# Kernel optimization log

Hardware: AMD Instinct MI355X
Metric: run time of the kernel (lower is better)

## Reference

```python
"""Hybrid decoder block: parallel gated branches (Griffin-style merge) of a causal
multi-scale pooling mixer (PoolFormer style) and chunked gated linear attention (GLA),
with sandwich RMSNorm (Gemma-2 style) around both the mixing sub-layer and a SwiGLU FFN.

Input  x: (BATCH, SEQ, D_MODEL) float32
Output  : (BATCH, SEQ, D_MODEL) float32
"""
import jax, jax.numpy as jnp
from jax import lax
import numpy as np

D_MODEL = 2048
BATCH = 4
SEQ = 8192
DEPTH = 1

POOL_WINDOWS = (2, 4, 8, 16)
POOL_GROUPS = 4
POOL_WIDTH = D_MODEL // 2
POOL_GROUP_DIM = POOL_WIDTH // POOL_GROUPS
GLA_HEADS = 4
GLA_KEY_DIM = D_MODEL // 2
GLA_VALUE_DIM = D_MODEL
GLA_HEAD_K = GLA_KEY_DIM // GLA_HEADS
GLA_HEAD_V = GLA_VALUE_DIM // GLA_HEADS
GLA_GATE_RANK = 16
GLA_GATE_TAU = 16.0
GLA_CHUNK = 64
D_FF = -(-8 * D_MODEL // (3 * 256)) * 256
N_BRANCHES = 2
EPS = 1e-6
IN_SIZES = (POOL_WIDTH, GLA_KEY_DIM, GLA_KEY_DIM, GLA_VALUE_DIM, GLA_GATE_RANK, GLA_VALUE_DIM, N_BRANCHES * D_MODEL)
D_IN = sum(IN_SIZES)


def rms_norm(x, g):
    xf = x.astype(jnp.float32)
    y = xf * lax.rsqrt(jnp.mean(xf * xf, axis=-1, keepdims=True) + EPS)
    return (y * g.astype(jnp.float32)).astype(x.dtype)


def split_combined(z):
    idx = [int(i) for i in np.cumsum(IN_SIZES)[:-1]]
    return jnp.split(z, idx, axis=-1)


def pool_mixer(p, w_pool, pool_scale):
    """p: (B,T,POOL_WIDTH). Per group: trailing-window mean (window w) minus token,
    then per-group linear map and per-channel scale."""
    B, T, _ = p.shape
    pg = p.reshape(B, T, POOL_GROUPS, POOL_GROUP_DIM).astype(jnp.float32)
    cs = jnp.concatenate([jnp.zeros((B, 1, POOL_GROUPS, POOL_GROUP_DIM), jnp.float32),
                          jnp.cumsum(pg, axis=1)], axis=1)
    pos = jnp.arange(T)
    outs = []
    for g, w in enumerate(POOL_WINDOWS):
        c = cs[:, :, g]
        lo = jnp.maximum(pos + 1 - w, 0)
        win_sum = c[:, 1:] - jnp.take(c, lo, axis=1)
        count = (pos + 1 - lo).astype(jnp.float32)
        outs.append(win_sum / count[None, :, None] - pg[:, :, g])
    d = jnp.stack(outs, axis=2).astype(p.dtype)
    y = jnp.einsum('btgc,gcd->btgd', d, w_pool).reshape(B, T, POOL_WIDTH)
    return y * pool_scale


def gla_chunked(q, k, v, log_a):
    """q,k,log_a: (B,T,H,dk); v: (B,T,H,dv). Causal gated linear attention:
    S_t = diag(a_t) S_{t-1} + k_t^T v_t,  o_t = q_t S_t. Chunkwise form."""
    B, T, H, dk = q.shape
    dv = v.shape[-1]
    nC = T // GLA_CHUNK
    C = GLA_CHUNK

    def chunks(t):
        return t.astype(jnp.float32).reshape(B, nC, C, H, t.shape[-1]).transpose(1, 0, 3, 2, 4)

    qc = chunks(q) * (dk ** -0.5)
    kc, vc = chunks(k), chunks(v)
    Gc = jnp.cumsum(chunks(log_a), axis=3)
    mask = jnp.tril(jnp.ones((C, C), dtype=bool))

    def step(S, inp):
        qi, ki, vi, Gi = inp
        o_inter = jnp.einsum('bhik,bhkv->bhiv', qi * jnp.exp(Gi), S)
        diff = Gi[:, :, :, None, :] - Gi[:, :, None, :, :]
        decay = jnp.exp(jnp.where(mask[:, :, None], diff, -jnp.inf))
        A = jnp.einsum('bhik,bhjk,bhijk->bhij', qi, ki, decay)
        o_intra = jnp.einsum('bhij,bhjv->bhiv', A, vi)
        G_last = Gi[:, :, -1]
        k_dec = ki * jnp.exp(G_last[:, :, None] - Gi)
        S_new = jnp.exp(G_last)[..., None] * S + jnp.einsum('bhjk,bhjv->bhkv', k_dec, vi)
        return S_new, o_inter + o_intra

    S0 = jnp.zeros((B, H, dk, dv), jnp.float32)
    _, o = lax.scan(step, S0, (qc, kc, vc, Gc))
    return o.transpose(1, 0, 3, 2, 4).reshape(B, T, H, dv).astype(v.dtype)


def setup_inputs(seed: int = 0) -> dict:
    key = jax.random.key(seed)
    ks = jax.random.split(key, 20)
    f32 = jnp.float32
    L = DEPTH

    def nrm(k, shape, fan_in):
        return jax.random.normal(k, shape, f32) * (fan_in ** -0.5)

    def gain(k, shape):
        return 1.0 + 0.05 * jax.random.normal(k, shape, f32)

    return {
        "x": jax.random.normal(ks[0], (BATCH, SEQ, D_MODEL), f32),
        "norm_mix_pre": gain(ks[1], (L, D_MODEL)),
        "w_in": nrm(ks[2], (L, D_MODEL, D_IN), D_MODEL),
        "w_gate_up": nrm(ks[3], (L, GLA_GATE_RANK, GLA_KEY_DIM), GLA_GATE_RANK),
        "b_gate": 0.1 * jax.random.normal(ks[4], (L, GLA_KEY_DIM), f32),
        "w_pool": nrm(ks[5], (L, POOL_GROUPS, POOL_GROUP_DIM, POOL_GROUP_DIM), POOL_GROUP_DIM),
        "pool_scale": gain(ks[6], (L, POOL_WIDTH)),
        "gla_norm": gain(ks[7], (L, GLA_HEAD_V)),
        "w_branch_a": nrm(ks[8], (L, POOL_WIDTH, D_MODEL), POOL_WIDTH),
        "w_branch_b": nrm(ks[9], (L, GLA_VALUE_DIM, D_MODEL), GLA_VALUE_DIM),
        "b_branch_gates": 0.01 * jax.random.normal(ks[10], (L, N_BRANCHES, D_MODEL), f32),
        "w_out": nrm(ks[11], (L, D_MODEL, D_MODEL), D_MODEL),
        "norm_mix_post": gain(ks[12], (L, D_MODEL)),
        "norm_ffn_pre": gain(ks[13], (L, D_MODEL)),
        "w_ffn_gate": nrm(ks[14], (L, D_MODEL, D_FF), D_MODEL),
        "w_ffn_up": nrm(ks[15], (L, D_MODEL, D_FF), D_MODEL),
        "w_ffn_down": nrm(ks[16], (L, D_FF, D_MODEL), D_FF),
        "norm_ffn_post": gain(ks[17], (L, D_MODEL)),
    }


def reference(x, norm_mix_pre, w_in, w_gate_up, b_gate, w_pool, pool_scale, gla_norm,
              w_branch_a, w_branch_b, b_branch_gates, w_out, norm_mix_post,
              norm_ffn_pre, w_ffn_gate, w_ffn_up, w_ffn_down, norm_ffn_post):
    B, T, _ = x.shape
    for l in range(DEPTH):
        h = rms_norm(x, norm_mix_pre[l])
        z = h @ w_in[l]
        p, q, k, v, g_lr, r, gate_logits = split_combined(z)
        y_a = pool_mixer(p, w_pool[l], pool_scale[l]) @ w_branch_a[l]
        log_a = jax.nn.log_sigmoid((g_lr @ w_gate_up[l] + b_gate[l]).astype(jnp.float32)) / GLA_GATE_TAU
        o = gla_chunked(q.reshape(B, T, GLA_HEADS, GLA_HEAD_K),
                        k.reshape(B, T, GLA_HEADS, GLA_HEAD_K),
                        v.reshape(B, T, GLA_HEADS, GLA_HEAD_V),
                        log_a.reshape(B, T, GLA_HEADS, GLA_HEAD_K))
        o = rms_norm(o, gla_norm[l]).reshape(B, T, GLA_VALUE_DIM) * jax.nn.silu(r)
        y_b = o @ w_branch_b[l]
        gates = jax.nn.sigmoid(gate_logits.reshape(B, T, N_BRANCHES, D_MODEL) + b_branch_gates[l])
        mixed = (gates[:, :, 0] * y_a + gates[:, :, 1] * y_b) @ w_out[l]
        x = x + rms_norm(mixed, norm_mix_post[l])
        h = rms_norm(x, norm_ffn_pre[l])
        f = (jax.nn.silu(h @ w_ffn_gate[l]) * (h @ w_ffn_up[l])) @ w_ffn_down[l]
        x = x + rms_norm(f, norm_ffn_post[l])
    return x
```

## Files before the change

kernel.hip:

```cpp
#include <hip/hip_runtime.h>
#include <hip/hip_cooperative_groups.h>
#include <cstdio>
#include <cstdint>
namespace cg = cooperative_groups;

namespace pg8 {
#define PG8_LAS __attribute__((address_space(3)))
typedef unsigned short bf16_t;
typedef short bf16x8 __attribute__((ext_vector_type(8)));
typedef float f32x4 __attribute__((ext_vector_type(4)));
typedef unsigned u32x4 __attribute__((ext_vector_type(4)));
constexpr int BM = 256, BK = 64, HALF = 128, HTB = HALF * BK * 2  , STAGE_BYTES = 8 * HTB, NXCD = 8, WGM = 8;

__host__ __device__ __forceinline__ int lds_byte(int r, int c) { const int st = (r >> 4) * 2 + (c >> 5), rr = r & 15, cc = c & 31, ob = rr * 64 + cc * 2; return st * 1024 + (ob ^ (((ob >> 9) & 1) << 5)); }
__host__ __device__ __forceinline__ void stage_rc(int b, int& R, int& C) { const int st = b / 1024, sb = b % 1024, swz = sb ^ (((sb >> 9) & 1) << 5); R = (st >> 1) * 16 + swz / 64; C = (st & 1) * 32 + (swz % 64) / 2; }
__host__ __device__ __forceinline__ int perm32(int rho) { const int n = rho >> 4, i = rho & 15; return 8 * (i >> 2) + 4 * n + (i & 3); }

struct Unit { int pm, pn; };
struct Gemm { const bf16_t* A; const bf16_t* Bt; int lda, ldb, K; size_t apn; };
struct StaticOrder {
    int nM, nN, nwg, G, c;
    __host__ __device__ void init(int M, int N, int G_, int c_) { nM = M / BM; nN = N / BM; nwg = nM * nN; G = G_; c = c_; }
    __host__ __device__ bool next(int i, Unit& u) const {
        const long L = (long)i * G + c; if (L >= nwg) return false;
// ... 275 lines not shown
    __syncthreads();
    f32x4 gn[8];
#pragma unroll
    for (int j = 0; j < 8; ++j) gn[j] = *(const f32x4*)(a.in[1] + 256 * j + 4 * lane);
    bf16* XN = (bf16*)(ws + WS_XN); float* glr = (float*)(ws + WS_GLR);
    typedef float f32x2 __attribute__((ext_vector_type(2)));
    f32x4 na[8], nb[8];
    if (gw < M / 2) {
#pragma unroll
        for (int j = 0; j < 8; ++j) { na[j] = *(const f32x4*)(a.in[0] + (size_t)(2 * gw) * D + 256 * j + 4 * lane); nb[j] = *(const f32x4*)(a.in[0] + (size_t)(2 * gw + 1) * D + 256 * j + 4 * lane); }
    }
    const int hi = lane >> 5;
    for (int pr = gw; pr < M / 2; pr += NGW) {
        const size_t ra = 2 * (size_t)pr, rb = ra + 1;
        f32x2 xab[8][4]; float ssa = 0.f, ssb = 0.f;
#pragma unroll
        for (int j = 0; j < 8; ++j) {
            const f32x4 va = na[j], vb = nb[j];
            ssa += (va[0] * va[0] + va[1] * va[1]) + (va[2] * va[2] + va[3] * va[3]); ssb += (vb[0] * vb[0] + vb[1] * vb[1]) + (vb[2] * vb[2] + vb[3] * vb[3]);
#pragma unroll
            for (int i = 0; i < 4; ++i) xab[j][i] = (f32x2){va[i] * gn[j][i], vb[i] * gn[j][i]}; }
        { const int nx = (pr + NGW < M / 2) ? pr + NGW : pr;
#pragma unroll
          for (int j = 0; j < 8; ++j) { na[j] = *(const f32x4*)(a.in[0] + (size_t)(2 * nx) * D + 256 * j + 4 * lane); nb[j] = *(const f32x4*)(a.in[0] + (size_t)(2 * nx + 1) * D + 256 * j + 4 * lane); } }
        const float rsa = rsqrtf(wave_sum(ssa) * (1.f / D) + EPS), rsb = rsqrtf(wave_sum(ssb) * (1.f / D) + EPS);
#pragma unroll
        for (int j = 0; j < 8; ++j) { v2u wa, wb; wa.x = pk(xab[j][0].x * rsa, xab[j][1].x * rsa); wa.y = pk(xab[j][2].x * rsa, xab[j][3].x * rsa); wb.x = pk(xab[j][0].y * rsb, xab[j][1].y * rsb); wb.y = pk(xab[j][2].y * rsb, xab[j][3].y * rsb);
            *(v2u*)(XN + ra * D + 256 * j + 4 * lane) = wa; *(v2u*)(XN + rb * D + 256 * j + 4 * lane) = wb; }
        float v[16];
#pragma unroll
        for (int jj = 0; jj < 16; ++jj) { f32x2 s0 = {0.f, 0.f}, s1 = {0.f, 0.f};
#pragma unroll
            for (int j = 0; j < 8; ++j) { const f32x4 w = *(const LAS f32x4*)(wgt + jj * 2048 + 256 * j + 4 * lane);
                s0 = xab[j][0] * w[0] + s0; s1 = xab[j][1] * w[1] + s1; s0 = xab[j][2] * w[2] + s0; s1 = xab[j][3] * w[3] + s1; }
            s0 = s0 + s1;
            const float mine = hi ? s0.y : s0.x, send = hi ? s0.x : s0.y;
            v[jj] = mine + __shfl_xor(send, 32); }
#pragma unroll
        for (int st = 0; st < 4; ++st) { const int n = 8 >> st, msk = 16 >> st; const bool b = (lane & msk) != 0;
#pragma unroll
            for (int i = 0; i < n; ++i) { const float mine = b ? v[i + n] : v[i], send = b ? v[i] : v[i + n]; v[i] = mine + __shfl_xor(send, msk); } }
        v[0] += __shfl_xor(v[0], 1);
        if ((lane & 1) == 0) glr[(ra + hi) * 16 + ((lane >> 1) & 15)] = v[0] * (hi ? rsb : rsa);
    }
}

template <int W> __device__ __forceinline__ void pool_block(const bf16* P, bf16* Dd, int tblk, int c8) {
    const int t0 = tblk * 8, pos0 = t0 & (T - 1);
    constexpr int R = W + 7;
    v4u rows[R];
#pragma unroll
    for (int r = 0; r < R; ++r) { const int dt = r - (W - 1); const bool valid = (pos0 + dt) >= 0;
        rows[r] = valid ? *(const v4u*)(P + (size_t)(t0 + dt) * 1024 + c8 * 8) : (v4u){0u, 0u, 0u, 0u}; }
    float s[8];
#pragma unroll
    for (int i = 0; i < 8; ++i) s[i] = 0.f;
#pragma unroll
    for (int r = 0; r < W - 1; ++r) { float f[8]; unpack8(rows[r], f);
#pragma unroll
        for (int i = 0; i < 8; ++i) s[i] += f[i]; }
#pragma unroll
    for (int o = 0; o < 8; ++o) {
        float cur[8]; unpack8(rows[o + W - 1], cur);
#pragma unroll
        for (int i = 0; i < 8; ++i) s[i] += cur[i];
        const int cnt = (pos0 + o + 1 < W) ? pos0 + o + 1 : W; const float inv = __builtin_amdgcn_rcpf((float)cnt);
        float d[8];
#pragma unroll
        for (int i = 0; i < 8; ++i) d[i] = s[i] * inv - cur[i];
        *(v4u*)(Dd + (size_t)(t0 + o) * 1024 + c8 * 8) = pack8(d);
        float old[8]; unpack8(rows[o], old);
#pragma unroll
        for (int i = 0; i < 8; ++i) s[i] -= old[i];
    }
}
__device__ __forceinline__ void pool_diff(const bf16* P, bf16* Dd, int lane, int wave, int G) {
    const int gw = blockIdx.x * 8 + wave, NGW = G * 8;
    for (int wi = gw; wi < 4 * (M / 16); wi += NGW) {
        const int g = (wi + (wi >> 11)) & 3, tp = wi >> 2, tblk = 2 * tp + (lane >> 5), c8 = g * 32 + (lane & 31);
        if (g == 0) pool_block<2>(P, Dd, tblk, c8); else if (g == 1) pool_block<4>(P, Dd, tblk, c8); else if (g == 2) pool_block<8>(P, Dd, tblk, c8); else pool_block<16>(P, Dd, tblk, c8);
    }
}

__device__ __forceinline__ void gla_prepass(const Args& a, LAS unsigned char* lds, int tid, int lane, int wave, int G) {
    unsigned char* ws = a.ws;
    constexpr int QS = 0, KS = 33792, WU = 67584;
    const bf16* Q = (const bf16*)(ws + Z_Q); bf16* Qp = (bf16*)(ws + WS_QP); const bf16* Kb = (const bf16*)(ws + Z_K); bf16* KdT = (bf16*)(ws + WS_KDT);
    bf16* Amat = (bf16*)((unsigned char*)a.out + DO_AMAT); float* avec = (float*)((unsigned char*)a.out + DO_AVEC);
    const float* glr = (const float*)(ws + WS_GLR);
    const int l15 = lane & 15, g4 = lane >> 4;
    for (int it = blockIdx.x; it < 2048; it += G) {
        const int bh = it >> 7, c = it & 127, b = bh >> 2, h = bh & 3; const size_t t0 = (size_t)b * T + (size_t)c * 64;
        const size_t trow = t0 + lane; const int kc0 = h * 256 + 32 * wave;
        f32x4 gl[4];
#pragma unroll
        for (int i = 0; i < 4; ++i) gl[i] = *(const f32x4*)(glr + trow * 16 + 4 * i);
        v4u qv[4], kv[4];
#pragma unroll
        for (int i = 0; i < 4; ++i) { qv[i] = *(const v4u*)(Q + trow * 1024 + kc0 + 8 * i); kv[i] = *(const v4u*)(Kb + trow * 1024 + kc0 + 8 * i); }
        for (int e = tid; e < 17 * 64; e += 512) { const int jr = e >> 6, c4 = (e & 63) * 4;
            const f32x4 v = (jr < 16) ? *(const f32x4*)(a.in[3] + jr * 1024 + h * 256 + c4) : *(const f32x4*)(a.in[4] + h * 256 + c4);
            *(LAS f32x4*)(lds + WU + (jr * 256 + c4) * 4) = v; }
        __syncthreads();
        float Gc[32];
#pragma unroll
        for (int q8 = 0; q8 < 8; ++q8) {
            f32x4 z = *(const LAS f32x4*)(lds + WU + (16 * 256 + 32 * wave + 4 * q8) * 4);
#pragma unroll
            for (int jr = 0; jr < 16; ++jr) { const f32x4 w = *(const LAS f32x4*)(lds + WU + (jr * 256 + 32 * wave + 4 * q8) * 4); z = z + w * gl[jr >> 2][jr & 3]; }
#pragma unroll
            for (int i = 0; i < 4; ++i) { const float zz = z[i]; Gc[4 * q8 + i] = (fminf(zz, 0.f) - __logf(1.f + __expf(-fabsf(zz)))) * 0.0625f; }
        }
#pragma unroll
        for (int d = 1; d < 64; d <<= 1) {
#pragma unroll
            for (int cc = 0; cc < 32; ++cc) { const float up = __shfl_up(Gc[cc], d); Gc[cc] += (lane >= d) ? up : 0.f; } }
        float kd[32]; unsigned qpk[16], kpk[16];
#pragma unroll
        for (int i = 0; i < 4; ++i) { float qf[8], kf[8]; unpack8(qv[i], qf); unpack8(kv[i], kf);
#pragma unroll
            for (int e = 0; e < 8; ++e) { const int cc = 8 * i + e; const float Gv = Gc[cc], Gl = __shfl(Gv, 63);
                const float eg = __expf(Gv), ie = __expf(-Gv);
                qf[e] = qf[e] * eg; kd[cc] = kf[e] * __expf(Gl - Gv); kf[e] = kf[e] * ie;
                if (lane == 63) Gc[cc] = eg; }
            const v4u qo = pack8(qf), ko = pack8(kf);
            *(v4u*)(Qp + trow * 1024 + kc0 + 8 * i) = qo;
            *(LAS v4u*)(lds + QS + lane * 528 + (32 * wave + 8 * i) * 2) = qo; *(LAS v4u*)(lds + KS + lane * 528 + (32 * wave + 8 * i) * 2) = ko; }
        if (lane == 63) {
#pragma unroll
            for (int i = 0; i < 8; ++i) *(f32x4*)(avec + (size_t)it * 256 + 32 * wave + 4 * i) = (f32x4){Gc[4 * i], Gc[4 * i + 1], Gc[4 * i + 2], Gc[4 * i + 3]}; }
#pragma unroll
        for (int cc = 0; cc < 32; cc += 2) { const unsigned p2 = pk(kd[cc], kd[cc + 1]);
            KdT[((size_t)it * 256 + 32 * wave + cc) * 64 + lane] = (unsigned short)(p2 & 0xffffu); KdT[((size_t)it * 256 + 32 * wave + cc + 1) * 64 + lane] = (unsigned short)(p2 >> 16); }
        __syncthreads();
        const int jt = wave >> 1, it0 = 2 * (wave & 1);
        f32x4 c0 = {0.f, 0.f, 0.f, 0.f}, c1 = c0;
#pragma unroll
        for (int kk = 0; kk < 8; ++kk) {
            const bf16x8 av = *(const LAS bf16x8*)(lds + KS + (16 * jt + l15) * 528 + (32 * kk + 8 * g4) * 2);
            const bf16x8 b0 = *(const LAS bf16x8*)(lds + QS + (16 * it0 + l15) * 528 + (32 * kk + 8 * g4) * 2);
            const bf16x8 b1 = *(const LAS bf16x8*)(lds + QS + (16 * it0 + 16 + l15) * 528 + (32 * kk + 8 * g4) * 2);
            c0 = __builtin_amdgcn_mfma_f32_16x16x32_bf16(av, b0, c0, 0, 0, 0); c1 = __builtin_amdgcn_mfma_f32_16x16x32_bf16(av, b1, c1, 0, 0, 0); }
        { const int jb = 16 * jt + 4 * g4; const int i0 = 16 * it0 + l15, i1 = i0 + 16;
          v2u w0, w1;
          w0.x = pk(jb + 0 <= i0 ? c0[0] : 0.f, jb + 1 <= i0 ? c0[1] : 0.f); w0.y = pk(jb + 2 <= i0 ? c0[2] : 0.f, jb + 3 <= i0 ? c0[3] : 0.f);
          w1.x = pk(jb + 0 <= i1 ? c1[0] : 0.f, jb + 1 <= i1 ? c1[1] : 0.f); w1.y = pk(jb + 2 <= i1 ? c1[2] : 0.f, jb + 3 <= i1 ? c1[3] : 0.f);
          *(v2u*)(Amat + (size_t)it * 4096 + i0 * 64 + jb) = w0; *(v2u*)(Amat + (size_t)it * 4096 + i1 * 64 + jb) = w1; }
        __syncthreads();
    }
}

__device__ __forceinline__ void gla_seq(const Args& a, LAS unsigned char* lds, int tid, int lane, int wave, int G, int vc) {
    unsigned char* ws = a.ws;
    constexpr int QS = 0, KT = 33792, AS = 70656, VT = 79872, ST = 84480, AV = 101376;
    const bf16* Q = (const bf16*)(ws + WS_QP); const bf16* KdT = (const bf16*)(ws + WS_KDT); const bf16* V = (const bf16*)(ws + Z_V); bf16* Ob = (bf16*)((unsigned char*)a.out + DO_O);
    const bf16* Amat = (const bf16*)((unsigned char*)a.out + DO_AMAT); const float* avec = (const float*)((unsigned char*)a.out + DO_AVEC);
    const int l15 = lane & 15, g4 = lane >> 4;
    for (int it = vc; it < 256; it += G) {
        const int vi = (it & 7) * 32 + (it >> 3), bh = vi >> 4, vs = vi & 15, b = bh >> 2, h = bh & 3;
        const size_t tb = (size_t)b * T;
        const bf16* qbase = Q + tb * 1024 + h * 256;
        const bf16* ktbase = KdT + (size_t)bh * 128 * 16384;
        const bf16* abase = Amat + (size_t)bh * 128 * 4096;
        const float* avbase = avec + (size_t)bh * 128 * 256;
        const bf16* vbase = V + tb * 2048 + h * 512 + vs * 32; bf16* obase = Ob + tb * 2048 + h * 512 + vs * 32;
        for (int e = tid; e < 16896 / 4; e += 512) ((LAS unsigned*)(lds + ST))[e] = 0u;
        f32x4 sacc[2][2];
#pragma unroll
        for (int i = 0; i < 2; ++i)
#pragma unroll
            for (int j = 0; j < 2; ++j) sacc[i][j] = (f32x4){0.f, 0.f, 0.f, 0.f};
        v4u rq0[4], rk0[4], ra0, rq1[4], rk1[4], ra1; v2u rv0, rv1; f32x4 rav0 = {0.f, 0.f, 0.f, 0.f}, rav1 = rav0;
#define GLA_LOAD(cc, S) do { \
        _Pragma("unroll") for (int r = 0; r < 4; ++r) { const int e = tid + 512 * r; rq##S[r] = *(const v4u*)(qbase + (size_t)((cc) * 64 + (e >> 5)) * 1024 + (e & 31) * 8); } \
        _Pragma("unroll") for (int r = 0; r < 4; ++r) rk##S[r] = *(const v4u*)(ktbase + (size_t)(cc) * 16384 + (size_t)(tid + 512 * r) * 8); \
        ra##S = *(const v4u*)(abase + (size_t)(cc) * 4096 + tid * 8); \
        rv##S = *(const v2u*)(vbase + (size_t)((cc) * 64 + (tid >> 3)) * 2048 + (tid & 7) * 4); \
        rav##S = *(const f32x4*)(avbase + (cc) * 256 + (tid & 63) * 4); } while (0)
#define GLA_STEP(c, S) do { \
            _Pragma("unroll") for (int r = 0; r < 4; ++r) { const int e = tid + 512 * r; *(LAS v4u*)(lds + QS + (e >> 5) * 528 + (e & 31) * 16) = rq##S[r]; *(LAS v4u*)(lds + KT + (e >> 3) * 144 + (e & 7) * 16) = rk##S[r]; } \
            *(LAS v4u*)(lds + AS + (tid >> 3) * 144 + (tid & 7) * 16) = ra##S; \
            { LAS unsigned short* vt = (LAS unsigned short*)(lds + VT); const int j = tid >> 3, n0 = 4 * (tid & 7); \
              vt[(n0 + 0) * 72 + j] = (unsigned short)(rv##S.x & 0xffffu); vt[(n0 + 1) * 72 + j] = (unsigned short)(rv##S.x >> 16); \
              vt[(n0 + 2) * 72 + j] = (unsigned short)(rv##S.y & 0xffffu); vt[(n0 + 3) * 72 + j] = (unsigned short)(rv##S.y >> 16); } \
            if (tid < 64) *(LAS f32x4*)(lds + AV + tid * 16) = rav##S; \
            BAR_LDS(); \
            GLA_LOAD(((c) + 2 < NCH ? (c) + 2 : NCH - 1), S); \
            { const int nt = wave & 1, itl = wave >> 1; \
              f32x4 oa = {0.f, 0.f, 0.f, 0.f}, ob = oa; \
              _Pragma("unroll") for (int kk = 0; kk < 8; kk += 2) { \
                  const bf16x8 a0 = *(const LAS bf16x8*)(lds + ST + (16 * nt + l15) * 528 + (32 * kk + 8 * g4) * 2), b0 = *(const LAS bf16x8*)(lds + QS + (16 * itl + l15) * 528 + (32 * kk + 8 * g4) * 2); \
                  const bf16x8 a1 = *(const LAS bf16x8*)(lds + ST + (16 * nt + l15) * 528 + (32 * kk + 32 + 8 * g4) * 2), b1 = *(const LAS bf16x8*)(lds + QS + (16 * itl + l15) * 528 + (32 * kk + 32 + 8 * g4) * 2); \
                  oa = __builtin_amdgcn_mfma_f32_16x16x32_bf16(a0, b0, oa, 0, 0, 0); ob = __builtin_amdgcn_mfma_f32_16x16x32_bf16(a1, b1, ob, 0, 0, 0); } \
              { const bf16x8 a0 = *(const LAS bf16x8*)(lds + VT + (16 * nt + l15) * 144 + (8 * g4) * 2), b0 = *(const LAS bf16x8*)(lds + AS + (16 * itl + l15) * 144 + (8 * g4) * 2); \
                const bf16x8 a1 = *(const LAS bf16x8*)(lds + VT + (16 * nt + l15) * 144 + (32 + 8 * g4) * 2), b1 = *(const LAS bf16x8*)(lds + AS + (16 * itl + l15) * 144 + (32 + 8 * g4) * 2); \
                oa = __builtin_amdgcn_mfma_f32_16x16x32_bf16(a0, b0, oa, 0, 0, 0); ob = __builtin_amdgcn_mfma_f32_16x16x32_bf16(a1, b1, ob, 0, 0, 0); } \
              oa = oa + ob; \
              v2u w; w.x = pk_c(oa[0], oa[1]); w.y = pk_c(oa[2], oa[3]); \
              *(v2u*)(obase + (size_t)((c) * 64 + 16 * itl + l15) * 2048 + 16 * nt + 4 * g4) = w; } \
            asm volatile("" ::: "memory"); \
            _Pragma("unroll") for (int kt = 0; kt < 2; ++kt) { \
                const f32x4 dec = *(const LAS f32x4*)(lds + AV + (32 * wave + 16 * kt + 4 * g4) * 4); \
                const bf16x8 ka0 = *(const LAS bf16x8*)(lds + KT + (32 * wave + 16 * kt + l15) * 144 + (8 * g4) * 2), ka1 = *(const LAS bf16x8*)(lds + KT + (32 * wave + 16 * kt + l15) * 144 + (32 + 8 * g4) * 2); \
                _Pragma("unroll") for (int nt = 0; nt < 2; ++nt) { \
                    const bf16x8 vb0 = *(const LAS bf16x8*)(lds + VT + (16 * nt + l15) * 144 + (8 * g4) * 2), vb1 = *(const LAS bf16x8*)(lds + VT + (16 * nt + l15) * 144 + (32 + 8 * g4) * 2); \
                    f32x4 sv = sacc[kt][nt] * dec; \
                    sv = __builtin_amdgcn_mfma_f32_16x16x32_bf16(ka0, vb0, sv, 0, 0, 0); sv = __builtin_amdgcn_mfma_f32_16x16x32_bf16(ka1, vb1, sv, 0, 0, 0); \
                    sacc[kt][nt] = sv; } } \
            BAR_LDS(); \
            _Pragma("unroll") for (int kt = 0; kt < 2; ++kt) \
                _Pragma("unroll") for (int nt = 0; nt < 2; ++nt) { const f32x4 sv = sacc[kt][nt]; v2u w; w.x = pk_c(sv[0], sv[1]); w.y = pk_c(sv[2], sv[3]); \
                    *(LAS v2u*)(lds + ST + (16 * nt + l15) * 528 + (32 * wave + 16 * kt + 4 * g4) * 2) = w; } \
        } while (0)
        GLA_LOAD(0, 0); GLA_LOAD(1, 1);
        for (int c = 0; c < NCH; c += 2) { GLA_STEP(c, 0); GLA_STEP(c + 1, 1); }
#undef GLA_LOAD
#undef GLA_STEP
        __syncthreads();
    }
}

__device__ __forceinline__ void on_pass(const Args& a, int lane, int wave, int G) {
    const bf16* O = (const bf16*)((unsigned char*)a.out + DO_O); bf16* ON = (bf16*)(a.ws + Z_V); const bf16* R = (const bf16*)(a.ws + Z_R);
    const f32x4 gA = *(const f32x4*)(a.in[7] + 8 * lane), gB = *(const f32x4*)(a.in[7] + 8 * lane + 4);
    const int gw = blockIdx.x * 8 + wave, NGW = G * 8;
    v4u ov[4], rv[4];
    if (gw < M) {
#pragma unroll
        for (int j = 0; j < 4; ++j) { ov[j] = *(const v4u*)(O + (size_t)gw * 2048 + 8 * lane + 512 * j); rv[j] = *(const v4u*)(R + (size_t)gw * 2048 + 8 * lane + 512 * j); }
    }
    for (int row = gw; row < M; row += NGW) {
        bf16* on = ON + (size_t)row * 2048 + 8 * lane;
        v4u oc[4], rc[4];
#pragma unroll
        for (int j = 0; j < 4; ++j) { oc[j] = ov[j]; rc[j] = rv[j]; }
        { const int nx = (row + NGW < M) ? row + NGW : row;
#pragma unroll
          for (int j = 0; j < 4; ++j) { ov[j] = *(const v4u*)(O + (size_t)nx * 2048 + 8 * lane + 512 * j); rv[j] = *(const v4u*)(R + (size_t)nx * 2048 + 8 * lane + 512 * j); } }
#pragma unroll
        for (int j = 0; j < 4; ++j) { float f[8], s[8]; unpack8(oc[j], f); unpack8(rc[j], s); float ss = 0.f;
#pragma unroll
            for (int i = 0; i < 8; ++i) ss += f[i] * f[i];
            const float rs = rsqrtf(wave_sum(ss) * (1.f / 512.f) + EPS);
#pragma unroll
            for (int i = 0; i < 4; ++i) { f[i] = f[i] * rs * gA[i] * s[i]; f[4 + i] = f[4 + i] * rs * gB[i] * s[4 + i]; }
            *(v4u*)(on + 512 * j) = pack8(f); }
    }
}
template <int MODE> __device__ __forceinline__ void res_pass(const float* xin, const bf16* U, const float* g1p, const float* g2p, float* out, bf16* H2, int lane, int wave, int G) {
    f32x4 g1[4][2], g2[4][2];
#pragma unroll
    for (int j = 0; j < 4; ++j)
#pragma unroll
        for (int q = 0; q < 2; ++q) { g1[j][q] = *(const f32x4*)(g1p + 512 * j + 8 * lane + 4 * q); if (MODE == 0) g2[j][q] = *(const f32x4*)(g2p + 512 * j + 8 * lane + 4 * q); }
    const int gw = blockIdx.x * 8 + wave, NGW = G * 8;
    for (int row = gw; row < M; row += NGW) {
        const size_t ro = (size_t)row * 2048 + 8 * lane;
        v4u uv[4]; f32x4 xv[4][2];
#pragma unroll
        for (int j = 0; j < 4; ++j) { uv[j] = *(const v4u*)(U + ro + 512 * j); xv[j][0] = *(const f32x4*)(xin + ro + 512 * j); xv[j][1] = *(const f32x4*)(xin + ro + 512 * j + 4); }
        float uf[4][8]; float ss = 0.f;
#pragma unroll
        for (int j = 0; j < 4; ++j) { unpack8(uv[j], uf[j]);
#pragma unroll
            for (int i = 0; i < 8; ++i) ss += uf[j][i] * uf[j][i]; }
        const float rs = rsqrtf(wave_sum(ss) * (1.f / 2048.f) + EPS);
        float s1 = 0.f;
#pragma unroll
        for (int j = 0; j < 4; ++j)
#pragma unroll
            for (int q = 0; q < 2; ++q)
#pragma unroll
                for (int i = 0; i < 4; ++i) { const float v = xv[j][q][i] + uf[j][4 * q + i] * rs * g1[j][q][i]; xv[j][q][i] = v; s1 += v * v; }
#pragma unroll
        for (int j = 0; j < 4; ++j) { *(f32x4*)(out + ro + 512 * j) = xv[j][0]; *(f32x4*)(out + ro + 512 * j + 4) = xv[j][1]; }
        if (MODE == 0) {
            const float r1 = rsqrtf(wave_sum(s1) * (1.f / 2048.f) + EPS);
#pragma unroll
            for (int j = 0; j < 4; ++j) { float f[8];
#pragma unroll
                for (int i = 0; i < 4; ++i) { f[i] = xv[j][0][i] * r1 * g2[j][0][i]; f[4 + i] = xv[j][1][i] * r1 * g2[j][1][i]; }
                *(v4u*)(H2 + ro + 512 * j) = pack8(f); }
        }
    }
}

#define XB_TMO      128
#define XB_XCNT(j)  (256  + 64 * (j))
#define XB_XSUB(j)  (1280 + 64 * (j))
#define XB_XGEN(j)  (2304 + 64 * (j))
#define XB_TOP      3328
#define XB_TOPGEN   3392
#define XCD_BAR_WORDS 3456
#define XB_SPIN_CAP (1u << 18)

__device__ __forceinline__ unsigned xb_ld(unsigned* p)              { return __hip_atomic_load(p, __ATOMIC_RELAXED, __HIP_MEMORY_SCOPE_AGENT); }
__device__ __forceinline__ unsigned xb_add(unsigned* p, unsigned v) { return __hip_atomic_fetch_add(p, v, __ATOMIC_RELAXED, __HIP_MEMORY_SCOPE_AGENT); }
__device__ __forceinline__ unsigned xb_xcc_id() { return (unsigned)__builtin_amdgcn_s_getreg((3 << 11) | 20) & 0xFu; }
#define XB_SPIN(cond, bar) do { unsigned _sp = 0; while (cond) { __builtin_amdgcn_s_sleep(1); \
    if ((++_sp & 255u) == 0u) { if (xb_ld(&(bar)[XB_TMO])) break; if (_sp > XB_SPIN_CAP) { atomicAdd(&(bar)[XB_TMO], 1u); break; } } } } while (0)

struct XcdBarrier {
    unsigned* bar; unsigned x;
    volatile LAS unsigned* st;
};

__device__ __forceinline__ void xcd_barrier_post(unsigned* bar, bool t0) {
    if (t0) (void)xb_add(&bar[XB_XCNT(xb_xcc_id())], 1u);
}
__device__ __forceinline__ void xcd_barrier_complete(unsigned* bar, unsigned x, unsigned& nloc, unsigned& nx) {
    const unsigned G = gridDim.x * gridDim.y * gridDim.z;
    unsigned sum, cnt, mine, sp = 0u;
    for (;;) {
        sum = 0u; cnt = 0u; mine = 0u;
#pragma unroll
        for (unsigned j = 0; j < 16; ++j) { const unsigned c = xb_ld(&bar[XB_XCNT(j)]); sum += c; cnt += (c > 0u) ? 1u : 0u; mine = (j == x) ? c : mine; }
        if (sum == G) break;
        __builtin_amdgcn_s_sleep(1);
        if ((++sp & 255u) == 0u) { if (xb_ld(&bar[XB_TMO])) break; if (sp > XB_SPIN_CAP) { atomicAdd(&bar[XB_TMO], 1u); break; } }
    }
    nloc = mine > 0u ? mine : 1u; nx = cnt > 0u ? cnt : 1u;
}

__device__ __forceinline__ void xcd_barrier(const XcdBarrier& b, const bool t0) {
    asm volatile("s_waitcnt vmcnt(0)" ::: "memory");
    __syncthreads();
    if (t0) {
        unsigned* bar = b.bar;
        __builtin_amdgcn_s_waitcnt(0);
        unsigned nloc = b.st[0], nx = b.st[1];
        if (nloc == 0u) { xcd_barrier_complete(bar, b.x, nloc, nx); b.st[0] = nloc; b.st[1] = nx; }
        const unsigned old = xb_add(&bar[XB_XSUB(b.x)], 1u);
        const unsigned gen = old / nloc;
        if (old + 1u == (gen + 1u) * nloc) {
            __builtin_amdgcn_fence(__ATOMIC_RELEASE, "agent");
            asm volatile("s_waitcnt vmcnt(0)" ::: "memory");
            const unsigned og = xb_add(&bar[XB_TOP], 1u);
            const unsigned tg = og / nx;
            if (og + 1u == (tg + 1u) * nx) xb_add(&bar[XB_TOPGEN], 1u);
            else XB_SPIN(xb_ld(&bar[XB_TOPGEN]) == tg, bar);
            __builtin_amdgcn_fence(__ATOMIC_ACQUIRE, "agent");
            xb_add(&bar[XB_XGEN(b.x)], 1u);
            asm volatile("s_waitcnt vmcnt(0)" ::: "memory");
        } else {
            XB_SPIN(xb_ld(&bar[XB_XGEN(b.x)]) == gen, bar);
            __builtin_amdgcn_fence(__ATOMIC_ACQUIRE, "agent");
            asm volatile("s_waitcnt vmcnt(0)" ::: "memory");
        }
    }
    __syncthreads();
}

#ifndef PH_MASK
#define PH_MASK 0xffff
#endif
#define PH(n) ((PH_MASK >> (n)) & 1)
#ifndef DBL_MASK
#define DBL_MASK 0x0
#endif
#define REP(k) (((DBL_MASK >> (k)) & 1) ? 2 : 1)
#define RUN(k, ...) for (int rep_ = 0; rep_ < REP(k); ++rep_) { if (rep_) { __syncthreads(); grid.sync(); } __VA_ARGS__ }
typedef const __attribute__((address_space(4))) Args* ArgsP;
__device__ __forceinline__ ArgsP get_args() { ArgsP p = (ArgsP)__builtin_amdgcn_kernarg_segment_ptr(); asm volatile("" : "+s"(p)); return p; }
__global__ void __launch_bounds__(512, 2) fwd_kernel(Args a_unused) {
    extern __shared__ __attribute__((aligned(16))) unsigned char lds_raw[];
    LAS unsigned char* lds = (LAS unsigned char*)lds_raw;
    cg::grid_group grid = cg::this_grid();
    const int wave_s = __builtin_amdgcn_readfirstlane(threadIdx.x >> 6); int tid, lane, wave; const int G = gridDim.x;
#define LAUNDER() do { unsigned m_ = ~0u; int w_ = wave_s; asm volatile("" : "+s"(m_), "+s"(w_)); lane = (int)__builtin_amdgcn_mbcnt_hi(m_, __builtin_amdgcn_mbcnt_lo(m_, 0u)); wave = w_; tid = (wave << 6) | lane; } while (0)
    { ArgsP ap0 = get_args(); unsigned* ctl = (unsigned*)(ap0->ws + WS_CTL);
// ... 128 lines not shown
```

Measured before the change: 4.693 ms.

## Double-buffer GLA sequential LDS tiles and load K/decay directly into registers

Restructures the GLA inter-chunk recurrence loop to double-buffer the Q, A, V and state tiles in LDS. Each step writes the next chunk's tiles while computing on the current ones, which removes one of the two barriers per chunk. The per-wave K^T fragments and decay vectors are now loaded straight from global memory into registers in MFMA layout, so they no longer go through LDS. This raises LDS footprint and register pressure and deepens the prefetch distance to three chunks.

```diff
diff --git a/kernel.hip b/kernel.hip
--- a/kernel.hip
+++ b/kernel.hip
@@ -451,10 +451,10 @@
 
 __device__ __forceinline__ void gla_seq(const Args& a, LAS unsigned char* lds, int tid, int lane, int wave, int G, int vc) {
     unsigned char* ws = a.ws;
-    constexpr int QS = 0, KT = 33792, AS = 70656, VT = 79872, ST = 84480, AV = 101376;
+    constexpr int QS0 = 0, QS1 = 33792, AS0 = 67584, AS1 = 76800, VT0 = 86016, VT1 = 90624, ST0 = 95232, ST1 = 112128;
     const bf16* Q = (const bf16*)(ws + WS_QP); const bf16* KdT = (const bf16*)(ws + WS_KDT); const bf16* V = (const bf16*)(ws + Z_V); bf16* Ob = (bf16*)((unsigned char*)a.out + DO_O);
     const bf16* Amat = (const bf16*)((unsigned char*)a.out + DO_AMAT); const float* avec = (const float*)((unsigned char*)a.out + DO_AVEC);
-    const int l15 = lane & 15, g4 = lane >> 4;
+    const int l15 = lane & 15, g4 = lane >> 4, nt_o = wave & 1, itl = wave >> 1;
     for (int it = vc; it < 256; it += G) {
         const int vi = (it & 7) * 32 + (it >> 3), bh = vi >> 4, vs = vi & 15, b = bh >> 2, h = bh & 3;
         const size_t tb = (size_t)b * T;
@@ -463,58 +463,62 @@
         const bf16* abase = Amat + (size_t)bh * 128 * 4096;
         const float* avbase = avec + (size_t)bh * 128 * 256;
         const bf16* vbase = V + tb * 2048 + h * 512 + vs * 32; bf16* obase = Ob + tb * 2048 + h * 512 + vs * 32;
-        for (int e = tid; e < 16896 / 4; e += 512) ((LAS unsigned*)(lds + ST))[e] = 0u;
+        for (int e = tid; e < 16896 / 4; e += 512) ((LAS unsigned*)(lds + ST0))[e] = 0u;
         f32x4 sacc[2][2];
 #pragma unroll
         for (int i = 0; i < 2; ++i)
 #pragma unroll
             for (int j = 0; j < 2; ++j) sacc[i][j] = (f32x4){0.f, 0.f, 0.f, 0.f};
-        v4u rq0[4], rk0[4], ra0, rq1[4], rk1[4], ra1; v2u rv0, rv1; f32x4 rav0 = {0.f, 0.f, 0.f, 0.f}, rav1 = rav0;
-#define GLA_LOAD(cc, S) do { \
-        _Pragma("unroll") for (int r = 0; r < 4; ++r) { const int e = tid + 512 * r; rq##S[r] = *(const v4u*)(qbase + (size_t)((cc) * 64 + (e >> 5)) * 1024 + (e & 31) * 8); } \
-        _Pragma("unroll") for (int r = 0; r < 4; ++r) rk##S[r] = *(const v4u*)(ktbase + (size_t)(cc) * 16384 + (size_t)(tid + 512 * r) * 8); \
-        ra##S = *(const v4u*)(abase + (size_t)(cc) * 4096 + tid * 8); \
-        rv##S = *(const v2u*)(vbase + (size_t)((cc) * 64 + (tid >> 3)) * 2048 + (tid & 7) * 4); \
-        rav##S = *(const f32x4*)(avbase + (cc) * 256 + (tid & 63) * 4); } while (0)
-#define GLA_STEP(c, S) do { \
-            _Pragma("unroll") for (int r = 0; r < 4; ++r) { const int e = tid + 512 * r; *(LAS v4u*)(lds + QS + (e >> 5) * 528 + (e & 31) * 16) = rq##S[r]; *(LAS v4u*)(lds + KT + (e >> 3) * 144 + (e & 7) * 16) = rk##S[r]; } \
-            *(LAS v4u*)(lds + AS + (tid >> 3) * 144 + (tid & 7) * 16) = ra##S; \
-            { LAS unsigned short* vt = (LAS unsigned short*)(lds + VT); const int j = tid >> 3, n0 = 4 * (tid & 7); \
-              vt[(n0 + 0) * 72 + j] = (unsigned short)(rv##S.x & 0xffffu); vt[(n0 + 1) * 72 + j] = (unsigned short)(rv##S.x >> 16); \
-              vt[(n0 + 2) * 72 + j] = (unsigned short)(rv##S.y & 0xffffu); vt[(n0 + 3) * 72 + j] = (unsigned short)(rv##S.y >> 16); } \
-            if (tid < 64) *(LAS f32x4*)(lds + AV + tid * 16) = rav##S; \
-            BAR_LDS(); \
-            GLA_LOAD(((c) + 2 < NCH ? (c) + 2 : NCH - 1), S); \
-            { const int nt = wave & 1, itl = wave >> 1; \
-              f32x4 oa = {0.f, 0.f, 0.f, 0.f}, ob = oa; \
+        v4u rq0[4], ra0, rq1[4], ra1, rk0[4], rk1[4]; v2u rv0, rv1; f32x4 rd0[2], rd1[2];
+#define CLAMPC(cc) ((cc) < NCH ? (cc) : NCH - 1)
+#define GL_COOP(cc, P) do { const int c_ = CLAMPC(cc); \
+        _Pragma("unroll") for (int r = 0; r < 4; ++r) { const int e = tid + 512 * r; rq##P[r] = *(const v4u*)(qbase + (size_t)(c_ * 64 + (e >> 5)) * 1024 + (e & 31) * 8); } \
+        ra##P = *(const v4u*)(abase + (size_t)c_ * 4096 + tid * 8); \
+        rv##P = *(const v2u*)(vbase + (size_t)(c_ * 64 + (tid >> 3)) * 2048 + (tid & 7) * 4); } while (0)
+#define GL_PRIV(cc, P) do { const int c_ = CLAMPC(cc); \
+        _Pragma("unroll") for (int kt = 0; kt < 2; ++kt) { \
+            _Pragma("unroll") for (int kk = 0; kk < 2; ++kk) rk##P[2 * kt + kk] = *(const v4u*)(ktbase + (size_t)c_ * 16384 + (32 * wave + 16 * kt + l15) * 64 + 32 * kk + 8 * g4); \
+            rd##P[kt] = *(const f32x4*)(avbase + c_ * 256 + 32 * wave + 16 * kt + 4 * g4); } } while (0)
+#define GL_TILES(P) do { \
+        _Pragma("unroll") for (int r = 0; r < 4; ++r) { const int e = tid + 512 * r; *(LAS v4u*)(lds + QS##P + (e >> 5) * 528 + (e & 31) * 16) = rq##P[r]; } \
+        *(LAS v4u*)(lds + AS##P + (tid >> 3) * 144 + (tid & 7) * 16) = ra##P; \
+        { LAS unsigned short* vt = (LAS unsigned short*)(lds + VT##P); const int j = tid >> 3, n0 = 4 * (tid & 7); \
+          vt[(n0 + 0) * 72 + j] = (unsigned short)(rv##P.x & 0xffffu); vt[(n0 + 1) * 72 + j] = (unsigned short)(rv##P.x >> 16); \
+          vt[(n0 + 2) * 72 + j] = (unsigned short)(rv##P.y & 0xffffu); vt[(n0 + 3) * 72 + j] = (unsigned short)(rv##P.y >> 16); } } while (0)
+#define GL_STEP(c, S, O) do { \
+            GL_TILES(O);                           \
+            GL_COOP((c) + 3, O); \
+            { f32x4 oa = {0.f, 0.f, 0.f, 0.f}, ob = oa; \
               _Pragma("unroll") for (int kk = 0; kk < 8; kk += 2) { \
-                  const bf16x8 a0 = *(const LAS bf16x8*)(lds + ST + (16 * nt + l15) * 528 + (32 * kk + 8 * g4) * 2), b0 = *(const LAS bf16x8*)(lds + QS + (16 * itl + l15) * 528 + (32 * kk + 8 * g4) * 2); \
-                  const bf16x8 a1 = *(const LAS bf16x8*)(lds + ST + (16 * nt + l15) * 528 + (32 * kk + 32 + 8 * g4) * 2), b1 = *(const LAS bf16x8*)(lds + QS + (16 * itl + l15) * 528 + (32 * kk + 32 + 8 * g4) * 2); \
+                  const bf16x8 a0 = *(const LAS bf16x8*)(lds + ST##S + (16 * nt_o + l15) * 528 + (32 * kk + 8 * g4) * 2), b0 = *(const LAS bf16x8*)(lds + QS##S + (16 * itl + l15) * 528 + (32 * kk + 8 * g4) * 2); \
+                  const bf16x8 a1 = *(const LAS bf16x8*)(lds + ST##S + (16 * nt_o + l15) * 528 + (32 * kk + 32 + 8 * g4) * 2), b1 = *(const LAS bf16x8*)(lds + QS##S + (16 * itl + l15) * 528 + (32 * kk + 32 + 8 * g4) * 2); \
                   oa = __builtin_amdgcn_mfma_f32_16x16x32_bf16(a0, b0, oa, 0, 0, 0); ob = __builtin_amdgcn_mfma_f32_16x16x32_bf16(a1, b1, ob, 0, 0, 0); } \
-              { const bf16x8 a0 = *(const LAS bf16x8*)(lds + VT + (16 * nt + l15) * 144 + (8 * g4) * 2), b0 = *(const LAS bf16x8*)(lds + AS + (16 * itl + l15) * 144 + (8 * g4) * 2); \
-                const bf16x8 a1 = *(const LAS bf16x8*)(lds + VT + (16 * nt + l15) * 144 + (32 + 8 * g4) * 2), b1 = *(const LAS bf16x8*)(lds + AS + (16 * itl + l15) * 144 + (32 + 8 * g4) * 2); \
+              { const bf16x8 a0 = *(const LAS bf16x8*)(lds + VT##S + (16 * nt_o + l15) * 144 + (8 * g4) * 2), b0 = *(const LAS bf16x8*)(lds + AS##S + (16 * itl + l15) * 144 + (8 * g4) * 2); \
+                const bf16x8 a1 = *(const LAS bf16x8*)(lds + VT##S + (16 * nt_o + l15) * 144 + (32 + 8 * g4) * 2), b1 = *(const LAS bf16x8*)(lds + AS##S + (16 * itl + l15) * 144 + (32 + 8 * g4) * 2); \
                 oa = __builtin_amdgcn_mfma_f32_16x16x32_bf16(a0, b0, oa, 0, 0, 0); ob = __builtin_amdgcn_mfma_f32_16x16x32_bf16(a1, b1, ob, 0, 0, 0); } \
               oa = oa + ob; \
               v2u w; w.x = pk_c(oa[0], oa[1]); w.y = pk_c(oa[2], oa[3]); \
-              *(v2u*)(obase + (size_t)((c) * 64 + 16 * itl + l15) * 2048 + 16 * nt + 4 * g4) = w; } \
-            asm volatile("" ::: "memory"); \
+              *(v2u*)(obase + (size_t)((c) * 64 + 16 * itl + l15) * 2048 + 16 * nt_o + 4 * g4) = w; } \
             _Pragma("unroll") for (int kt = 0; kt < 2; ++kt) { \
-                const f32x4 dec = *(const LAS f32x4*)(lds + AV + (32 * wave + 16 * kt + 4 * g4) * 4); \
-                const bf16x8 ka0 = *(const LAS bf16x8*)(lds + KT + (32 * wave + 16 * kt + l15) * 144 + (8 * g4) * 2), ka1 = *(const LAS bf16x8*)(lds + KT + (32 * wave + 16 * kt + l15) * 144 + (32 + 8 * g4) * 2); \
                 _Pragma("unroll") for (int nt = 0; nt < 2; ++nt) { \
-                    const bf16x8 vb0 = *(const LAS bf16x8*)(lds + VT + (16 * nt + l15) * 144 + (8 * g4) * 2), vb1 = *(const LAS bf16x8*)(lds + VT + (16 * nt + l15) * 144 + (32 + 8 * g4) * 2); \
-                    f32x4 sv = sacc[kt][nt] * dec; \
-                    sv = __builtin_amdgcn_mfma_f32_16x16x32_bf16(ka0, vb0, sv, 0, 0, 0); sv = __builtin_amdgcn_mfma_f32_16x16x32_bf16(ka1, vb1, sv, 0, 0, 0); \
+                    const bf16x8 vb0 = *(const LAS bf16x8*)(lds + VT##S + (16 * nt + l15) * 144 + (8 * g4) * 2), vb1 = *(const LAS bf16x8*)(lds + VT##S + (16 * nt + l15) * 144 + (32 + 8 * g4) * 2); \
+                    f32x4 sv = sacc[kt][nt] * rd##S[kt]; \
+                    sv = __builtin_amdgcn_mfma_f32_16x16x32_bf16(__builtin_bit_cast(bf16x8, rk##S[2 * kt]), vb0, sv, 0, 0, 0); sv = __builtin_amdgcn_mfma_f32_16x16x32_bf16(__builtin_bit_cast(bf16x8, rk##S[2 * kt + 1]), vb1, sv, 0, 0, 0); \
                     sacc[kt][nt] = sv; } } \
-            BAR_LDS(); \
             _Pragma("unroll") for (int kt = 0; kt < 2; ++kt) \
                 _Pragma("unroll") for (int nt = 0; nt < 2; ++nt) { const f32x4 sv = sacc[kt][nt]; v2u w; w.x = pk_c(sv[0], sv[1]); w.y = pk_c(sv[2], sv[3]); \
-                    *(LAS v2u*)(lds + ST + (16 * nt + l15) * 528 + (32 * wave + 16 * kt + 4 * g4) * 2) = w; } \
+                    *(LAS v2u*)(lds + ST##O + (16 * nt + l15) * 528 + (32 * wave + 16 * kt + 4 * g4) * 2) = w; }     \
+            GL_PRIV((c) + 2, S); \
+            BAR_LDS(); \
         } while (0)
-        GLA_LOAD(0, 0); GLA_LOAD(1, 1);
-        for (int c = 0; c < NCH; c += 2) { GLA_STEP(c, 0); GLA_STEP(c + 1, 1); }
-#undef GLA_LOAD
-#undef GLA_STEP
+        GL_COOP(0, 0); GL_TILES(0); GL_COOP(1, 1); GL_COOP(2, 0); GL_PRIV(0, 0); GL_PRIV(1, 1);
+        BAR_LDS();
+        for (int c = 0; c < NCH; c += 2) { GL_STEP(c, 0, 1); GL_STEP(c + 1, 1, 0); }
+#undef CLAMPC
+#undef GL_COOP
+#undef GL_PRIV
+#undef GL_TILES
+#undef GL_STEP
         __syncthreads();
     }
 }
```

Measured after the change: 4.676 ms, median of 2. Within noise of the previous version (-0.4%).
